# Performance work log

Hardware: AMD Instinct MI355X
Metric: run time of the kernel (lower is better)

The kernel has to match this reference:

```python
import math
import jax
import jax.numpy as jnp
from jax import lax

D_MODEL = 1024
BATCH = 32
SEQ = 2048
DEPTH = 4

GRID_W = 64
CTX_LEN = 256
N_MIXERS = 4
EPS = 1e-6
ROPE_THETA = 10000.0
Q_BLOCK = 128
NEG_INF = -1e30

MLA_HEADS = 16
MLA_NOPE = 64
MLA_ROPE = 32
MLA_QK = MLA_NOPE + MLA_ROPE
MLA_V = 64
MLA_Q_LORA = 384
MLA_KV_LORA = 256

S5_GROUP = 16
S5_GROUPS = D_MODEL // S5_GROUP
S5_STATE = 64
S5_DT_MIN = 1e-3
S5_DT_MAX = 1e-1

NA_HEADS = 16
NA_HEAD_DIM = D_MODEL // NA_HEADS
NA_WIN_H = 8
NA_WIN_W = 16

GQA_HEADS = 8
GQA_KV_HEADS = 2
GQA_HEAD_DIM = D_MODEL // GQA_HEADS

FFN_HIDDEN = -(-(8 * D_MODEL) // (3 * 256)) * 256


def rmsnorm(x, g):
    xf = x.astype(jnp.float32)
    y = xf * lax.rsqrt(jnp.mean(xf * xf, axis=-1, keepdims=True) + EPS)
    return (y * g.astype(jnp.float32)).astype(x.dtype)


def modulate(x, g, shift, scale):
    return rmsnorm(x, g) * (1 + scale) + shift


def ada_terms(cvec, w, b):
    m = jax.nn.silu(cvec) @ w + b
    return jnp.split(m[..., None, :], 6, axis=-1)


def swiglu(h, w_in, w_out):
    a, b = jnp.split(h @ w_in, 2, axis=-1)
    return (jax.nn.silu(a) * b) @ w_out


def axial_rope_tables(n_tokens, rot_dim):
    t = jnp.arange(n_tokens, dtype=jnp.int32)
    axis_dim = rot_dim // 2
    inv_freq = ROPE_THETA ** (-jnp.arange(0, axis_dim, 2, dtype=jnp.float32) / axis_dim)

    def table(pos):
        ang = pos.astype(jnp.float32)[:, None] * inv_freq[None, :]
        return jnp.cos(ang), jnp.sin(ang)

    return table(t // GRID_W), table(t % GRID_W)


def rotate_pairs(x, cos, sin):
    d2 = x.shape[-1] // 2
    x1, x2 = x[..., :d2], x[..., d2:]
    c, s = cos[:, None, :], sin[:, None, :]
    return jnp.concatenate([x1 * c - x2 * s, x1 * s + x2 * c], axis=-1).astype(x.dtype)


def apply_axial_rope(x, tables):
    (cos_r, sin_r), (cos_c, sin_c) = tables
    half = x.shape[-1] // 2
    return jnp.concatenate([rotate_pairs(x[..., :half], cos_r, sin_r),
                            rotate_pairs(x[..., half:], cos_c, sin_c)], axis=-1)


def ctx_attention(q, k, v):
    B, C, H, dk = q.shape
    Hk = k.shape[2]
    qg = q.reshape(B, C, Hk, H // Hk, dk)
    s = jnp.einsum('bqkgd,bnkd->bkgqn', qg, k).astype(jnp.float32) * (dk ** -0.5)
    p = jax.nn.softmax(s, axis=-1).astype(v.dtype)
    o = jnp.einsum('bkgqn,bnkd->bqkgd', p, v)
    return o.reshape(B, C, H, v.shape[-1])


def latent_attention(q, kc, vc, kl, vl):
    B, S, H, dk = q.shape
    Hk = kl.shape[2]
    G = H // Hk
    dv = vl.shape[-1]
    k = jnp.concatenate([kc, kl], axis=1)
    v = jnp.concatenate([vc, vl], axis=1)
    nb = S // Q_BLOCK
    qb = q.reshape(B, nb, Q_BLOCK, Hk, G, dk).transpose(1, 0, 2, 3, 4, 5)
    scale = dk ** -0.5

    def one_block(qi):
        s = jnp.einsum('bqkgd,bnkd->bkgqn', qi, k).astype(jnp.float32) * scale
        p = jax.nn.softmax(s, axis=-1).astype(v.dtype)
        return jnp.einsum('bkgqn,bnkd->bqkgd', p, v)

    o = lax.map(one_block, qb)
    return o.transpose(1, 0, 2, 3, 4, 5).reshape(B, S, H, dv)


def qk_normed_qkv(h, w_qkv, n_q, n_kv, dh, g_qn, g_kn, tables, need_q):
    B, L, _ = h.shape
    q_cols = n_q * dh
    if need_q:
        z = h @ w_qkv
        q = rmsnorm(z[..., :q_cols].reshape(B, L, n_q, dh), g_qn)
        kv = z[..., q_cols:]
    else:
        q = None
        kv = h @ w_qkv[:, q_cols:]
    k = rmsnorm(kv[..., :n_kv * dh].reshape(B, L, n_kv, dh), g_kn)
    v = kv[..., n_kv * dh:].reshape(B, L, n_kv, dh)
    if tables is not None:
        k = apply_axial_rope(k, tables)
        if need_q:
            q = apply_axial_rope(q, tables)
    return q, k, v


def mla_queries(h, w_in, g_q, w_uq, g_qn, tables):
    B, L, _ = h.shape
    cq = rmsnorm(h @ w_in[:, :MLA_Q_LORA], g_q)
    q = rmsnorm((cq @ w_uq).reshape(B, L, MLA_HEADS, MLA_QK), g_qn)
    if tables is not None:
        q = jnp.concatenate([q[..., :MLA_NOPE], apply_axial_rope(q[..., MLA_NOPE:], tables)], axis=-1)
    return q


def mla_keys_values(h, w_in, g_kv, w_ukv, g_kn, tables):
    B, L, _ = h.shape
    z = h @ w_in[:, MLA_Q_LORA:]
    ckv = rmsnorm(z[..., :MLA_KV_LORA], g_kv)
    k_rope = jnp.broadcast_to(z[..., None, MLA_KV_LORA:], (B, L, MLA_HEADS, MLA_ROPE))
    kv = (ckv @ w_ukv).reshape(B, L, MLA_HEADS, MLA_NOPE + MLA_V)
    k = rmsnorm(jnp.concatenate([kv[..., :MLA_NOPE], k_rope], axis=-1), g_kn)
    if tables is not None:
        k = jnp.concatenate([k[..., :MLA_NOPE], apply_axial_rope(k[..., MLA_NOPE:], tables)], axis=-1)
    return k, kv[..., MLA_NOPE:]


def mla_mixer(hc, hl, w_in, g_q, g_kv, w_uq, w_ukv, g_qn, g_kn, w_o, tables, ctx_out):
    B, S, _ = hl.shape
    kc, vc = mla_keys_values(hc, w_in, g_kv, w_ukv, g_kn, None)
    kl, vl = mla_keys_values(hl, w_in, g_kv, w_ukv, g_kn, tables)
    ql = mla_queries(hl, w_in, g_q, w_uq, g_qn, tables)
    yl = latent_attention(ql, kc, vc, kl, vl).reshape(B, S, MLA_HEADS * MLA_V) @ w_o
    yc = None
    if ctx_out:
        qc = mla_queries(hc, w_in, g_q, w_uq, g_qn, None)
        yc = ctx_attention(qc, kc, vc).reshape(B, hc.shape[1], MLA_HEADS * MLA_V) @ w_o
    return yc, yl


def s5_discretise(a_re, a_im, log_dt, b_re, b_im):
    f32 = jnp.float32
    a_re, a_im = a_re.astype(f32), a_im.astype(f32)
    b_re, b_im = b_re.astype(f32), b_im.astype(f32)
    dt = jnp.exp(log_dt.astype(f32))[:, None]
    mag = jnp.exp(dt * a_re)
    ab_re = mag * jnp.cos(dt * a_im)
    ab_im = mag * jnp.sin(dt * a_im)
    den = a_re * a_re + a_im * a_im
    nr = ab_re - 1.0
    f_re = (nr * a_re + ab_im * a_im) / den
    f_im = (ab_im * a_re - nr * a_im) / den
    bb_re = f_re[..., None] * b_re - f_im[..., None] * b_im
    bb_im = f_re[..., None] * b_im + f_im[..., None] * b_re
    return ab_re, ab_im, bb_re, bb_im


def complex_affine_combine(e1, e2):
    a1r, a1i, b1r, b1i = e1
    a2r, a2i, b2r, b2i = e2
    return (a2r * a1r - a2i * a1i, a2r * a1i + a2i * a1r,
            a2r * b1r - a2i * b1i + b2r, a2r * b1i + a2i * b1r + b2i)


def s5_scan(ab_re, ab_im, bu_re, bu_im, reverse):
    L = bu_re.shape[1]
    a_re = jnp.broadcast_to(ab_re, (1, L) + ab_re.shape)
    a_im = jnp.broadcast_to(ab_im, (1, L) + ab_im.shape)
    _, _, h_re, h_im = lax.associative_scan(complex_affine_combine, (a_re, a_im, bu_re, bu_im),
                                            reverse=reverse, axis=1)
    return h_re, h_im


def s5_drive(u, bb_re, bb_im):
    return (jnp.einsum('blgc,gpc->blgp', u, bb_re), jnp.einsum('blgc,gpc->blgp', u, bb_im))


def s5_readout(h_re, h_im, c_re, c_im):
    return jnp.einsum('blgp,gcp->blgc', h_re, c_re) - jnp.einsum('blgp,gcp->blgc', h_im, c_im)


def s5_glu(y, w_glu):
    g = jax.nn.gelu(y)
    a, b = jnp.split(g @ w_glu, 2, axis=-1)
    return a * jax.nn.sigmoid(b)


def s5_mixer(hc, hl, a_re, a_im, log_dt, b_re, b_im, c_re, c_im, d_skip, w_glu, ctx_out):
    f32 = jnp.float32
    B, S, D = hl.shape
    C = hc.shape[1]
    uc = hc.astype(f32).reshape(B, C, S5_GROUPS, S5_GROUP)
    ul = hl.astype(f32).reshape(B, S, S5_GROUPS, S5_GROUP)
    yl = d_skip.astype(f32) * hl.astype(f32)
    yc = d_skip.astype(f32) * hc.astype(f32) if ctx_out else None
    for direction in range(2):
        reverse = direction == 1
        ab_re, ab_im, bb_re, bb_im = s5_discretise(a_re[direction], a_im[direction], log_dt[direction],
                                                   b_re[direction], b_im[direction])
        cr, ci = c_re[direction].astype(f32), c_im[direction].astype(f32)
        bc_re, bc_im = s5_drive(uc, bb_re, bb_im)
        sc_re, sc_im = s5_scan(ab_re, ab_im, bc_re, bc_im, reverse)
        edge_c = 0 if reverse else C - 1
        h0_re, h0_im = sc_re[:, edge_c], sc_im[:, edge_c]
        bl_re, bl_im = s5_drive(ul, bb_re, bb_im)
        edge_l = S - 1 if reverse else 0
        bl_re = bl_re.at[:, edge_l].add(ab_re * h0_re - ab_im * h0_im)
        bl_im = bl_im.at[:, edge_l].add(ab_re * h0_im + ab_im * h0_re)
        sl_re, sl_im = s5_scan(ab_re, ab_im, bl_re, bl_im, reverse)
        yl = yl + s5_readout(sl_re, sl_im, cr, ci).reshape(B, S, D)
        if ctx_out:
            yc = yc + s5_readout(sc_re, sc_im, cr, ci).reshape(B, C, D)
    out_l = s5_glu(yl.astype(hl.dtype), w_glu)
    out_c = s5_glu(yc.astype(hc.dtype), w_glu) if ctx_out else None
    return out_c, out_l


def na_mixer(hc, hl, w_qkv, g_qn, g_kn, rpb, w_o, ctx_out):
    B, S, _ = hl.shape
    rows = S // GRID_W
    kh = min(NA_WIN_H, rows)
    qc, kc, vc = qk_normed_qkv(hc, w_qkv, NA_HEADS, NA_HEADS, NA_HEAD_DIM, g_qn, g_kn, None, ctx_out)
    ql, kl, vl = qk_normed_qkv(hl, w_qkv, NA_HEADS, NA_HEADS, NA_HEAD_DIM, g_qn, g_kn, None, True)
    grid = (B, rows, GRID_W, NA_HEADS, NA_HEAD_DIM)
    q_grid, k_grid, v_grid = ql.reshape(grid), kl.reshape(grid), vl.reshape(grid)
    j = jnp.arange(GRID_W)
    col_start = jnp.clip(j - NA_WIN_W // 2, 0, GRID_W - NA_WIN_W)
    col_ok = (j[None, :] >= col_start[:, None]) & (j[None, :] < col_start[:, None] + NA_WIN_W)
    col_idx = jnp.clip(j[None, :] - j[:, None] + NA_WIN_W - 1, 0, 2 * NA_WIN_W - 2)
    key_ok = jnp.broadcast_to(col_ok[:, None, :], (GRID_W, kh, GRID_W)).reshape(GRID_W, kh * GRID_W)
# ... rest of the reference not shown
```

## Files before the change

### kernel.hip

```cpp
#include <hip/hip_runtime.h>
#include <hip/hip_cooperative_groups.h>
#include <cstdio>
#include <cstring>
namespace cg = cooperative_groups;

#define DI __device__ __forceinline__
#define LAS __attribute__((address_space(3)))
typedef unsigned short bf16_t;
typedef short bf16x8 __attribute__((ext_vector_type(8)));
typedef short s16x4 __attribute__((ext_vector_type(4)));
typedef float f32x4 __attribute__((ext_vector_type(4)));
typedef float f32x16 __attribute__((ext_vector_type(16)));
typedef unsigned u32x4 __attribute__((ext_vector_type(4)));
typedef unsigned u32x2 __attribute__((ext_vector_type(2)));
typedef __bf16 bf2_t __attribute__((ext_vector_type(2)));
typedef float f2_t __attribute__((ext_vector_type(2)));

constexpr int NB = 32, SEQ = 2048, CTXL = 256, TT = 2304, NR = NB * TT, DM = 1024, FH = 2816;
constexpr float EPS = 1e-6f, LOG2E = 1.4426950408889634f, L2_10000 = 13.287712379549449f;
constexpr int LDS_BYTES = 133120 + 64;

enum { I_X, I_C, I_CTX, I_CCTX, I_ADAW, I_ADAB, I_NMIX, I_NFFN, I_FWIN, I_FWOUT,
       I_MWIN, I_MGQ, I_MGKV, I_MWUQ, I_MWUKV, I_MGQN, I_MGKN, I_MWO,
       I_SARE, I_SAIM, I_SLDT, I_SBRE, I_SBIM, I_SCRE, I_SCIM, I_SD, I_SWGLU,
       I_NWQKV, I_NGQN, I_NGKN, I_NRPB, I_NWO, I_GWQKV, I_GGQN, I_GGKN, I_GWO, N_IN };

constexpr size_t SZ_WFI = (size_t)5632 * 1024 * 2, SZ_WFO = (size_t)1024 * 2816 * 2;
constexpr size_t OFF_WFI = 0;
constexpr size_t OFF_WFO = OFF_WFI + 4 * SZ_WFI;
constexpr size_t OFF_WMI = OFF_WFO + 4 * SZ_WFO;
constexpr size_t OFF_WUQ = OFF_WMI + (size_t)768 * 1024 * 2;
constexpr size_t OFF_WUKV = OFF_WUQ + (size_t)1536 * 384 * 2;
constexpr size_t OFF_WMO = OFF_WUKV + (size_t)2048 * 256 * 2;
constexpr size_t OFF_WGLU = OFF_WMO + (size_t)1024 * 1024 * 2;
constexpr size_t OFF_WNQ = OFF_WGLU + (size_t)2048 * 1024 * 2;
constexpr size_t OFF_WNO = OFF_WNQ + (size_t)3072 * 1024 * 2;
constexpr size_t OFF_WGQ = OFF_WNO + (size_t)1024 * 1024 * 2;
constexpr size_t OFF_WGO = OFF_WGQ + (size_t)1536 * 1024 * 2;
constexpr size_t OFF_ADA = OFF_WGO + (size_t)1024 * 1024 * 2;
constexpr size_t OFF_XC = OFF_ADA + (size_t)4 * 33 * 6144 * 4;
constexpr size_t OFF_HB = OFF_XC + (size_t)NB * CTXL * 1024 * 4;
constexpr size_t OFF_BIG = OFF_HB + (size_t)NR * 1024 * 2;
constexpr size_t OFF_KV = OFF_BIG;
constexpr size_t OFF_QB = OFF_KV + (size_t)NR * 2560 * 2;
constexpr size_t OFF_Z = OFF_QB + (size_t)NR * 1536 * 2;
constexpr size_t OFF_BAR = OFF_Z + (size_t)NR * 768 * 2;
constexpr size_t WS_NEED = OFF_BAR + 16384;

struct Params {
    const float* in[N_IN];
    float* out;
    unsigned char* ws;
    int ph_lo, ph_hi;
};

DI unsigned pk_bf16(float a, float b) { f2_t v = {a, b}; bf2_t r = __builtin_convertvector(v, bf2_t); return __builtin_bit_cast(unsigned, r); }
DI float bf_lo(unsigned u) { return __uint_as_float(u << 16); }
DI float bf_hi(unsigned u) { return __uint_as_float(u & 0xffff0000u); }
DI float wsum(float v) {
#pragma unroll
    for (int o = 32; o > 0; o >>= 1) v += __shfl_xor(v, o);
    return v;
}
DI int otid() { int t = threadIdx.x; asm volatile("" : "+v"(t)); return t; }
DI int obid() { int b = blockIdx.x; asm volatile("" : "+s"(b)); return b; }
DI int clampi(int v, int lo, int hi) { return v < lo ? lo : (v > hi ? hi : v); }
DI float fexp2(float x) { return __builtin_amdgcn_exp2f(x); }
DI float frcp(float x) { return __builtin_amdgcn_rcpf(x); }
DI float silu_f(float a) { return a * frcp(1.f + __expf(-a)); }
DI float sigmoid_f(float a) { return frcp(1.f + __expf(-a)); }
DI float gelu_tanh(float y) {
    const float z = 0.7978845608028654f * (y + 0.044715f * y * y * y);
    const float t = 1.f - 2.f * frcp(__expf(2.f * z) + 1.f);
    return 0.5f * y * (1.f + t);
}
DI void unpack8(const u32x4 u, float* f) {
#pragma unroll
    for (int i = 0; i < 4; ++i) { f[2 * i] = bf_lo(u[i]); f[2 * i + 1] = bf_hi(u[i]); }
}
DI u32x4 pack8(const float* f) { return (u32x4){pk_bf16(f[0], f[1]), pk_bf16(f[2], f[3]), pk_bf16(f[4], f[5]), pk_bf16(f[6], f[7])}; }

namespace pg8 {
constexpr int BM = 256, BK = 64, HALF = 128, HTB = HALF * BK * 2, NXCD = 8, WGM = 8;
DI int lds_byte(int r, int c) { const int st = (r >> 4) * 2 + (c >> 5), rr = r & 15, cc = c & 31, ob = rr * 64 + cc * 2; return st * 1024 + (ob ^ (((ob >> 9) & 1) << 5)); }
DI void stage_rc(int b, int& R, int& C) { const int st = b / 1024, sb = b % 1024, swz = sb ^ (((sb >> 9) & 1) << 5); R = (st >> 1) * 16 + swz / 64; C = (st & 1) * 32 + (swz % 64) / 2; }
DI int perm32(int rho) { const int n = rho >> 4, i = rho & 15; return 8 * (i >> 2) + 4 * n + (i & 3); }
struct Unit { int pm, pn; };
struct Gemm { const bf16_t* A; const bf16_t* Bt; int M, N, K, lda; };
struct Order {
    int nM, nN, nwg, G, c, skip;
    DI void init(int N, int G_, int c_, int skipctx) { skip = skipctx; nM = skipctx ? 256 : 288; nN = N / BM; nwg = nM * nN; G = G_; c = c_; }
    DI bool next(int i, Unit& u) const {
        const long L = (long)i * G + c; if (L >= nwg) return false;
        int wgid = (int)L; { const int q = nwg / NXCD, r = nwg % NXCD, xcd = wgid % NXCD, off = wgid / NXCD; wgid = (xcd < r ? xcd * (q + 1) : r * (q + 1) + (xcd - r) * q) + off; }
        const int nig = WGM * nN, gid = wgid / nig, fm = gid * WGM, gsz = (nM - fm) < WGM ? (nM - fm) : WGM;
        int pm = fm + ((wgid % nig) % gsz); u.pn = (wgid % nig) / gsz;
        if (skip) pm = pm + (pm >> 3) + 1;
        u.pm = pm; return true;
    }
};

DI float* tile_res_base(float* lat, float* xc, int pm) { const int bb = pm / 9, sub = pm - bb * 9; return sub == 0 ? xc + ((size_t)bb * CTXL << 10) : lat + ((size_t)(bb * SEQ + (sub - 1) * 256) << 10); }
DI int tile_ada_row(int pm) { const int bb = pm / 9, sub = pm - bb * 9; return sub == 0 ? 32 : bb; }

struct EpiStore {
    static constexpr bool PERM = true;
    bf16_t* O; int ldc; int remap;
    DI void operator()(const f32x4 (&acc)[2][2][4][2], const Unit& u, int wr, int wc, int fr, int fq) const {
        const int row0 = u.pm * BM + wr * 64 + fr, col0 = u.pn * BM + wc * 32 + 8 * fq;
#pragma unroll
        for (int ai = 0; ai < 2; ++ai)
#pragma unroll
            for (int m = 0; m < 4; ++m) {
                bf16_t* rowp = O + (size_t)(row0 + ai * HALF + m * 16) * ldc;
#pragma unroll
                for (int bj = 0; bj < 2; ++bj) {
                    const int c = col0 + bj * HALF; const int cc = remap ? (c >> 7) * 160 + (c & 127) : c;
                    const f32x4 v0 = acc[ai][bj][m][0], v1 = acc[ai][bj][m][1];
                    *(u32x4*)(rowp + cc) = (u32x4){pk_bf16(v0[0], v0[1]), pk_bf16(v0[2], v0[3]), pk_bf16(v1[0], v1[1]), pk_bf16(v1[2], v1[3])};
                }
            }
    }
};
struct EpiSwiglu {
    static constexpr bool PERM = true;
    bf16_t* O; int ldc;
    DI void operator()(const f32x4 (&acc)[2][2][4][2], const Unit& u, int wr, int wc, int fr, int fq) const {
        const int row0 = u.pm * BM + wr * 64 + fr, col0 = u.pn * HALF + wc * 32 + 8 * fq;
#pragma unroll
        for (int ai = 0; ai < 2; ++ai)
#pragma unroll
            for (int m = 0; m < 4; ++m) {
                float v[8];
#pragma unroll
                for (int n = 0; n < 2; ++n)
#pragma unroll
                    for (int i = 0; i < 4; ++i) v[n * 4 + i] = silu_f(acc[ai][0][m][n][i]) * acc[ai][1][m][n][i];
                *(u32x4*)(O + (size_t)(row0 + ai * HALF + m * 16) * ldc + col0) = pack8(v);
            }
    }
};
struct EpiGluRes {
    static constexpr bool PERM = true;
    float* lat; float* xc; const float* ada; int gidx;
    DI void operator()(const f32x4 (&acc)[2][2][4][2], const Unit& u, int wr, int wc, int fr, int fq) const {
        float* base = tile_res_base(lat, xc, u.pm);
        const float* gate = ada + (size_t)tile_ada_row(u.pm) * 6144 + gidx * 1024;
        const int col0 = u.pn * HALF + wc * 32 + 8 * fq;
        const f32x4 g0 = *(const f32x4*)(gate + col0), g1 = *(const f32x4*)(gate + col0 + 4);
#pragma unroll
        for (int ai = 0; ai < 2; ++ai)
#pragma unroll
            for (int m = 0; m < 4; ++m) {
                float* rp = base + ((size_t)(ai * HALF + wr * 64 + m * 16 + fr) << 10) + col0;
                f32x4 x0 = *(f32x4*)rp, x1 = *(f32x4*)(rp + 4);
#pragma unroll
                for (int i = 0; i < 4; ++i) {
                    x0[i] += g0[i] * (acc[ai][0][m][0][i] * sigmoid_f(acc[ai][1][m][0][i]));
                    x1[i] += g1[i] * (acc[ai][0][m][1][i] * sigmoid_f(acc[ai][1][m][1][i]));
                }
                *(f32x4*)rp = x0; *(f32x4*)(rp + 4) = x1;
            }
    }
};
struct EpiRes {
    static constexpr bool PERM = false;
    float* lat; float* xc; const float* ada; int gidx; const float* lat_in; const float* xc_in;
    DI void operator()(const f32x4 (&acc)[2][2][4][2], const Unit& u, int wr, int wc, int fr, int fq) const {
        float* base = tile_res_base(lat, xc, u.pm);
        const float* base_in = tile_res_base((float*)lat_in, (float*)xc_in, u.pm);
        const float* gate = ada + (size_t)tile_ada_row(u.pm) * 6144 + gidx * 1024;
        const int col0 = u.pn * BM + wc * 32 + 4 * fq;
        f32x4 gv[2][2];
#pragma unroll
        for (int bj = 0; bj < 2; ++bj)
#pragma unroll
            for (int n = 0; n < 2; ++n) gv[bj][n] = *(const f32x4*)(gate + col0 + bj * HALF + n * 16);
#pragma unroll
        for (int ai = 0; ai < 2; ++ai)
#pragma unroll
            for (int m = 0; m < 4; ++m) {
                float* rp = base + ((size_t)(ai * HALF + wr * 64 + m * 16 + fr) << 10) + col0;
                const float* rpi = base_in + ((size_t)(ai * HALF + wr * 64 + m * 16 + fr) << 10) + col0;
#pragma unroll
                for (int bj = 0; bj < 2; ++bj)
#pragma unroll
                    for (int n = 0; n < 2; ++n) {
                        f32x4 x = *(const f32x4*)(rpi + bj * HALF + n * 16);
                        x += gv[bj][n] * acc[ai][bj][m][n];
                        *(f32x4*)(rp + bj * HALF + n * 16) = x;
                    }
            }
    }
};

template <class Epi>
DI void gemm_phase(LAS unsigned char* lds, const Gemm g, const Order& S, const Epi& E) {
    const int TIDX = otid(); const int BIDX = obid(); (void)TIDX; (void)BIDX;
    const int tid = TIDX, wid = __builtin_amdgcn_readfirstlane(tid >> 6), lane = tid & 63, wr = wid >> 2, wc = wid & 3, fr = lane & 15, fq = lane >> 4;
    const int K = g.K, nt = K / BK;
    unsigned voffA[2], voffB[2];
#pragma unroll
// ... 15 lines not shown
#define PG8_WAIT_V(n) asm volatile("s_waitcnt vmcnt(" #n ")" ::: "memory")
#define PG8_WAIT_L(n) asm volatile("s_waitcnt lgkmcnt(" #n ")" ::: "memory")
#define PG8_BAR __builtin_amdgcn_s_barrier()
#define PG8_SCHED __builtin_amdgcn_sched_barrier(0)
    Unit cur, nxt; int ui = 0;
    if (!S.next(0, cur)) return;
    f32x4 acc[2][2][4][2];
#pragma unroll
    for (int a = 0; a < 2; ++a)
#pragma unroll
        for (int b = 0; b < 2; ++b)
#pragma unroll
            for (int m = 0; m < 4; ++m)
#pragma unroll
                for (int n = 0; n < 2; ++n) acc[a][b][m][n] = (f32x4){0.f, 0.f, 0.f, 0.f};
    bf16x8 At[4][2], B0[2][2], B1[2][2];
    const char* cA = (const char*)g.A + (size_t)cur.pm * tstepA; const char* cB = (const char*)g.Bt + (size_t)cur.pn * tstep;
    PG8_STAGE(PG8_SB(0, 0), cB, voffB); PG8_STAGE(PG8_SA(0, 0), cA, voffA); PG8_STAGE(PG8_SB(0, 1), cB + hstep, voffB); PG8_STAGE(PG8_SA(0, 1), cA + hstepA, voffA);
    if (wr == 1) PG8_BAR;
    PG8_WAIT_V(4); PG8_BAR;
    PG8_STAGE(PG8_SB(1, 0), cB + kstep, voffB); PG8_STAGE(PG8_SA(1, 0), cA + kstep, voffA); PG8_STAGE(PG8_SB(1, 1), cB + hstep + kstep, voffB);
    PG8_WAIT_V(6); PG8_BAR;
    for (;;) {
        const bool has_next = S.next(ui + 1, nxt);
        const char* nA = has_next ? (const char*)g.A + (size_t)nxt.pm * tstepA : cA; const char* nB = has_next ? (const char*)g.Bt + (size_t)nxt.pn * tstep : cB;
        for (int t = 0; t < nt; t += 2) {
            const bool last = (t == nt - 2);
            const char* a1 = cA + (size_t)(t + 1) * kstep;
            const char* a2 = last ? nA : cA + (size_t)(t + 2) * kstep; const char* b2 = last ? nB : cB + (size_t)(t + 2) * kstep;
            const char* a3 = a2 + kstep; const char* b3 = b2 + kstep;
            PG8_LDB(B0, 0, 0); PG8_SCHED; PG8_LDA(At, 0, 0); PG8_STAGE(PG8_SA(1, 1), a1 + hstepA, voffA);
            PG8_WAIT_L(8); PG8_BAR; PG8_WAIT_L(0); PG8_MMA(0, 0, At, B0); PG8_BAR; PG8_SCHED;
            PG8_LDB(B1, 0, 1); PG8_STAGE(PG8_SB(0, 0), b2, voffB);
            PG8_BAR; PG8_WAIT_L(0); PG8_MMA(0, 1, At, B1); PG8_BAR;
            PG8_LDA(At, 0, 1); PG8_STAGE(PG8_SA(0, 0), a2, voffA);
            PG8_BAR; PG8_WAIT_L(0); PG8_MMA(1, 0, At, B0); PG8_BAR; PG8_SCHED;
            PG8_STAGE(PG8_SB(0, 1), b2 + hstep, voffB);
            PG8_WAIT_V(6); PG8_BAR; PG8_MMA(1, 1, At, B1); PG8_BAR;
            PG8_LDB(B0, 1, 0); PG8_SCHED; PG8_LDA(At, 1, 0); PG8_STAGE(PG8_SA(0, 1), a2 + hstepA, voffA);
            PG8_WAIT_L(8); PG8_BAR; PG8_WAIT_L(0); PG8_MMA(0, 0, At, B0); PG8_BAR; PG8_SCHED;
            PG8_LDB(B1, 1, 1); PG8_STAGE(PG8_SB(1, 0), b3, voffB);
            PG8_BAR; PG8_WAIT_L(0); PG8_MMA(0, 1, At, B1); PG8_BAR;
            PG8_LDA(At, 1, 1); PG8_STAGE(PG8_SA(1, 0), a3, voffA);
            PG8_BAR; PG8_WAIT_L(0); PG8_MMA(1, 0, At, B0); PG8_BAR; PG8_SCHED;
            PG8_STAGE(PG8_SB(1, 1), b3 + hstep, voffB);
            PG8_WAIT_V(6); PG8_BAR; PG8_MMA(1, 1, At, B1); PG8_BAR;
        }
        E(acc, cur, wr, wc, fr, fq);
        if (!has_next) break;
#pragma unroll
        for (int a = 0; a < 2; ++a)
#pragma unroll
            for (int b = 0; b < 2; ++b)
#pragma unroll
                for (int m = 0; m < 4; ++m)
#pragma unroll
                    for (int n = 0; n < 2; ++n) acc[a][b][m][n] = (f32x4){0.f, 0.f, 0.f, 0.f};
        cur = nxt; cA = nA; cB = nB; ++ui;
    }
    PG8_WAIT_V(0);
    if (wr == 0) PG8_BAR;
    PG8_BAR;
#undef PG8_SA
#undef PG8_SB
#undef PG8_STAGE
#undef PG8_LDA
#undef PG8_LDB
#undef PG8_MMA
#undef PG8_WAIT_V
#undef PG8_WAIT_L
#undef PG8_BAR
#undef PG8_SCHED
}
}

template <class Epi>
DI void run_gemm(LAS unsigned char* lds, const bf16_t* A, int lda, const bf16_t* Bt, int N, int K, int skipctx, const Epi& E) {
    const int BIDX = obid();
    pg8::Order S; S.init(N, (int)gridDim.x, BIDX, skipctx);
    pg8::Gemm g{A, Bt, NR, N, K, lda};
    pg8::gemm_phase<Epi>(lds, g, S, E);
}

struct WDesc { const float* src; bf16_t* dst; int K, N, Nout, half; const float* kscale; };
DI WDesc wdesc_of(const Params& p, int m) {
    unsigned char* ws = p.ws;
    if (m < 4) return WDesc{p.in[I_FWIN] + (size_t)m * 1024 * 5632, (bf16_t*)(ws + OFF_WFI + m * SZ_WFI), 1024, 5632, 5632, 2816, nullptr};
    if (m < 8) return WDesc{p.in[I_FWOUT] + (size_t)(m - 4) * 2816 * 1024, (bf16_t*)(ws + OFF_WFO + (m - 4) * SZ_WFO), 2816, 1024, 1024, 0, nullptr};
    switch (m) {
        case 8: return WDesc{p.in[I_MWIN], (bf16_t*)(ws + OFF_WMI), 1024, 672, 768, 0, nullptr};
        case 9: return WDesc{p.in[I_MWUQ], (bf16_t*)(ws + OFF_WUQ), 384, 1536, 1536, 0, p.in[I_MGQ]};
        case 10: return WDesc{p.in[I_MWUKV], (bf16_t*)(ws + OFF_WUKV), 256, 2048, 2048, 0, p.in[I_MGKV]};
        case 11: return WDesc{p.in[I_MWO], (bf16_t*)(ws + OFF_WMO), 1024, 1024, 1024, 0, nullptr};
        case 12: return WDesc{p.in[I_SWGLU], (bf16_t*)(ws + OFF_WGLU), 1024, 2048, 2048, 1024, nullptr};
        case 13: return WDesc{p.in[I_NWQKV], (bf16_t*)(ws + OFF_WNQ), 1024, 3072, 3072, 0, nullptr};
        case 14: return WDesc{p.in[I_NWO], (bf16_t*)(ws + OFF_WNO), 1024, 1024, 1024, 0, nullptr};
        case 15: return WDesc{p.in[I_GWQKV], (bf16_t*)(ws + OFF_WGQ), 1024, 1536, 1536, 0, nullptr};
        default: return WDesc{p.in[I_GWO], (bf16_t*)(ws + OFF_WGO), 1024, 1024, 1024, 0, nullptr};
    }
}
DI void prep_tile(LAS float* tile, const WDesc w, int tidx, int lane) {
    const int ntk = w.K / 64;
    const int kt = tidx % ntk, nt = tidx / ntk;
    const int n0 = nt * 64;
    int scol = n0;
    if (w.half) { const int t256 = n0 >> 8, ww = n0 & 255; scol = (ww >= 128 ? w.half : 0) + t256 * 128 + (ww & 127); }
    const int c4 = (lane & 15) * 4;
    f32x4 v[16];
#pragma unroll
    for (int i = 0; i < 16; ++i) {
        const int r = (lane >> 4) + 4 * i;
        v[i] = (f32x4){0.f, 0.f, 0.f, 0.f};
        if (scol + c4 < w.N) v[i] = *(const f32x4*)(w.src + (size_t)(kt * 64 + r) * w.N + scol + c4);
    }
#pragma unroll
    for (int i = 0; i < 16; ++i) {
        const int r = (lane >> 4) + 4 * i;
        f32x4 x = v[i];
        if (w.kscale) x *= w.kscale[kt * 64 + r];
#pragma unroll
        for (int j = 0; j < 4; ++j) tile[r * 65 + c4 + j] = x[j];
    }
    bf16_t* d = w.dst + (size_t)(n0 + lane) * w.K + kt * 64;
#pragma unroll
    for (int q = 0; q < 8; ++q) {
        float f[8];
#pragma unroll
        for (int k = 0; k < 8; ++k) f[k] = tile[(q * 8 + k) * 65 + lane];
        *(u32x4*)(d + q * 8) = pack8(f);
    }
}

DI void ada_item(const Params& p, float* ADA, int item, int lane) {
    const int layer = item / 192, n0 = (item - layer * 192) * 32;
    const int r = lane & 31, kh = lane >> 5;
    const float* W = p.in[I_ADAW] + (size_t)layer * 1024 * 6144 + n0 + r;
    const float* cb = p.in[I_C] + r * 1024 + kh * 8;
    const float* cc = p.in[I_CCTX] + kh * 8;
    f32x16 acc;
#pragma unroll
    for (int i = 0; i < 16; ++i) acc[i] = 0.f;
    float accc = 0.f;
    for (int k0 = 0; k0 < 1024; k0 += 32) {
        float wv[16], cv[16], xv[16];
#pragma unroll
        for (int h2 = 0; h2 < 2; ++h2) {
            const f32x4 c0 = *(const f32x4*)(cb + k0 + h2 * 16), c1 = *(const f32x4*)(cb + k0 + h2 * 16 + 4);
            const f32x4 x0 = *(const f32x4*)(cc + k0 + h2 * 16), x1 = *(const f32x4*)(cc + k0 + h2 * 16 + 4);
#pragma unroll
            for (int u = 0; u < 4; ++u) { cv[h2 * 8 + u] = c0[u]; cv[h2 * 8 + 4 + u] = c1[u]; xv[h2 * 8 + u] = x0[u]; xv[h2 * 8 + 4 + u] = x1[u]; }
#pragma unroll
            for (int u = 0; u < 8; ++u) wv[h2 * 8 + u] = W[(size_t)(k0 + h2 * 16 + kh * 8 + u) * 6144];
        }
#pragma unroll
        for (int u = 0; u < 16; ++u) {
            acc = __builtin_amdgcn_mfma_f32_32x32x2f32(silu_f(cv[u]), wv[u], acc, 0, 0, 0);
            accc += silu_f(xv[u]) * wv[u];
        }
    }
    accc += __shfl_xor(accc, 32);
    const float bias = p.in[I_ADAB][layer * 6144 + n0 + r];
#pragma unroll
    for (int i = 0; i < 16; ++i) {
        const int v = (i & 3) + 8 * (i >> 2) + 4 * kh;
        ADA[((size_t)layer * 33 + v) * 6144 + n0 + r] = acc[i] + bias;
    }
    if (kh == 0) ADA[((size_t)layer * 33 + 32) * 6144 + n0 + r] = accc + bias;
}

DI void phase0(LAS unsigned char* lds, const Params& p, float* ADA, unsigned* counter) {
    const int TIDX = otid();
    const int wave = __builtin_amdgcn_readfirstlane(TIDX >> 6), lane = TIDX & 63;
    LAS float* tile = (LAS float*)(lds + wave * 16640);
    constexpr int NADA = 4 * 192;
    for (;;) {
        int item = 0;
        if (lane == 0) item = (int)atomicAdd(counter, 1u);
        item = __builtin_amdgcn_readfirstlane(item);
        if (item < NADA) { ada_item(p, ADA, item, lane); continue; }
        int t = item - NADA, m = 0;
        bool found = false;
        for (m = 0; m < 17; ++m) {
            const WDesc w = wdesc_of(p, m);
            const int nt = (w.K / 64) * (w.Nout / 64);
            if (t < nt) { prep_tile(tile, w, t, lane); found = true; break; }
            t -= nt;
        }
        if (!found) break;
    }
}

DI void norm_phase(const float* lat_in, const float* ctx_in, float* lat_out, float* ctx_out, bool copy, const float* g,
                   const float* ada, int shidx, bf16_t* H, bool skipctx) {
    const int TIDX = otid(); const int BIDX = obid(); (void)TIDX; (void)BIDX;
    const int wave = TIDX >> 6, lane = TIDX & 63;
    for (int row = BIDX * 8 + wave; row < NR; row += gridDim.x * 8) {
// ... 453 lines not shown
        unsigned* bar = b.bar;
        __builtin_amdgcn_s_waitcnt(0);
        unsigned nloc = b.st[0], nx = b.st[1];
        if (nloc == 0u) { xcd_barrier_complete(bar, b.x, nloc, nx); b.st[0] = nloc; b.st[1] = nx; }
        const unsigned old = xb_add(&bar[XB_XSUB(b.x)], 1u);
        const unsigned gen = old / nloc;
        if (old + 1u == (gen + 1u) * nloc) {
            __builtin_amdgcn_fence(__ATOMIC_RELEASE, "agent");
            asm volatile("s_waitcnt vmcnt(0)" ::: "memory");
            const unsigned og = xb_add(&bar[XB_TOP], 1u);
            const unsigned tg = og / nx;
            if (og + 1u == (tg + 1u) * nx) xb_add(&bar[XB_TOPGEN], 1u);
            else XB_SPIN(xb_ld(&bar[XB_TOPGEN]) == tg, bar);
            __builtin_amdgcn_fence(__ATOMIC_ACQUIRE, "agent");
            xb_add(&bar[XB_XGEN(b.x)], 1u);
            asm volatile("s_waitcnt vmcnt(0)" ::: "memory");
        } else {
            XB_SPIN(xb_ld(&bar[XB_XGEN(b.x)]) == gen, bar);
            __builtin_amdgcn_fence(__ATOMIC_ACQUIRE, "agent");
            asm volatile("s_waitcnt vmcnt(0)" ::: "memory");
        }
    }
    __syncthreads();
}

__global__ void __launch_bounds__(512, 2) mega(const Params p) {
    extern __shared__ __attribute__((aligned(16))) unsigned char shm[];
    LAS unsigned char* lds = (LAS unsigned char*)shm;
    cg::grid_group grid = cg::this_grid();
    LAS unsigned* xbst = (LAS unsigned*)(lds + 133120);
    if (threadIdx.x < 4) xbst[threadIdx.x] = 0u;
    __syncthreads();
    const XcdBarrier xb = xcd_barrier_post((unsigned*)(p.ws + OFF_BAR), (volatile LAS unsigned*)xbst);
    unsigned char* ws = p.ws;
    float* ADA = (float*)(ws + OFF_ADA);
    float* XC = (float*)(ws + OFF_XC);
    bf16_t* HB = (bf16_t*)(ws + OFF_HB);
    float* LAT = p.out;
    int pid = 0;
#define PH_BEGIN if (pid >= p.ph_lo && pid < p.ph_hi) {
#define PH_END if (pid + 1 < p.ph_hi) { if (pid == 0) grid.sync(); else xcd_barrier(xb); } } ++pid;

    PH_BEGIN
    {
        phase0(lds, p, ADA, (unsigned*)(ws + OFF_BAR + 14336));
    }
    PH_END

    for (int layer = 0; layer < 4; ++layer) {
        const float* ada = ADA + (size_t)layer * 33 * 6144;
        const int last = layer == 3;
        PH_BEGIN
        norm_phase(layer == 0 ? p.in[I_X] : LAT, layer == 0 ? p.in[I_CTX] : XC, LAT, XC, false, p.in[I_NMIX] + layer * 1024, ada, 0, HB, false);
        PH_END
        if (layer == 0) {
            bf16_t* Z = (bf16_t*)(ws + OFF_Z); bf16_t* KV = (bf16_t*)(ws + OFF_KV); bf16_t* QB = (bf16_t*)(ws + OFF_QB);
            PH_BEGIN
            run_gemm(lds, HB, 1024, (const bf16_t*)(ws + OFF_WMI), 768, 1024, 0, pg8::EpiStore{Z, 768, 0});
            PH_END
            PH_BEGIN
            run_gemm(lds, Z, 768, (const bf16_t*)(ws + OFF_WUQ), 1536, 384, 0, pg8::EpiStore{QB, 1536, 0});
            run_gemm(lds, Z + 384, 768, (const bf16_t*)(ws + OFF_WUKV), 2048, 256, 0, pg8::EpiStore{KV, 2560, 1});
            PH_END
            PH_BEGIN
            mla_r2(QB, KV, Z, p.in[I_MGQN], p.in[I_MGKN]);
            PH_END
            PH_BEGIN
            attn_phase<96, 64, 0>(lds, AttnArgs{QB, KV, KV + 96, HB, 1536, 96, 2560, 160, 2560, 160, 16, 0, 1, nullptr, 0.10206207261596575f * LOG2E});
            PH_END
            PH_BEGIN
            run_gemm(lds, HB, 1024, (const bf16_t*)(ws + OFF_WMO), 1024, 1024, 0, pg8::EpiRes{LAT, XC, ada, 2, p.in[I_X], p.in[I_CTX]});
            PH_END
        } else if (layer == 1) {
            bf16_t* YF = (bf16_t*)(ws + OFF_BIG);
            PH_BEGIN
            s5_scan_phase(lds, p, HB, YF);
            PH_END
            PH_BEGIN
            run_gemm(lds, HB, 1024, (const bf16_t*)(ws + OFF_WGLU), 2048, 1024, 0, pg8::EpiGluRes{LAT, XC, ada, 2});
            PH_END
        } else if (layer == 2) {
            bf16_t* QKV = (bf16_t*)(ws + OFF_BIG);
            PH_BEGIN
            run_gemm(lds, HB, 1024, (const bf16_t*)(ws + OFF_WNQ), 3072, 1024, 0, pg8::EpiStore{QKV, 3072, 0});
            PH_END
            PH_BEGIN
            headnorm_phase<64, 4, 0>(QKV, 3072, 16, 1024, 16, p.in[I_NGQN], p.in[I_NGKN]);
            PH_END
            PH_BEGIN
            attn_phase<64, 64, 1>(lds, AttnArgs{QKV, QKV + 1024, QKV + 2048, HB, 3072, 64, 3072, 64, 3072, 64, 16, 0, 1, p.in[I_NRPB], 0.125f * LOG2E});
            PH_END
            PH_BEGIN
            run_gemm(lds, HB, 1024, (const bf16_t*)(ws + OFF_WNO), 1024, 1024, 0, pg8::EpiRes{LAT, XC, ada, 2, LAT, XC});
            PH_END
        } else {
            bf16_t* QKV = (bf16_t*)(ws + OFF_BIG);
            PH_BEGIN
            run_gemm(lds, HB, 1024, (const bf16_t*)(ws + OFF_WGQ), 1536, 1024, 0, pg8::EpiStore{QKV, 1536, 0});
            PH_END
            PH_BEGIN
            headnorm_phase<128, 8, 1>(QKV, 1536, 8, 1024, 2, p.in[I_GGQN], p.in[I_GGKN]);
            PH_END
            PH_BEGIN
            attn_phase<128, 128, 0>(lds, AttnArgs{QKV, QKV + 1024, QKV + 1280, HB, 1536, 128, 1536, 128, 1536, 128, 8, 2, 0, nullptr, 0.08838834764831845f * LOG2E});
            PH_END
            PH_BEGIN
            run_gemm(lds, HB, 1024, (const bf16_t*)(ws + OFF_WGO), 1024, 1024, 1, pg8::EpiRes{LAT, XC, ada, 2, LAT, XC});
            PH_END
        }
        bf16_t* ACT = (bf16_t*)(ws + OFF_BIG);
        PH_BEGIN
        norm_phase(LAT, XC, LAT, XC, false, p.in[I_NFFN] + layer * 1024, ada, 3, HB, last);
        PH_END
        PH_BEGIN
        run_gemm(lds, HB, 1024, (const bf16_t*)(ws + OFF_WFI + layer * SZ_WFI), 5632, 1024, last, pg8::EpiSwiglu{ACT, FH});
        PH_END
        PH_BEGIN
        run_gemm(lds, ACT, 2816, (const bf16_t*)(ws + OFF_WFO + layer * SZ_WFO), 1024, 2816, last, pg8::EpiRes{LAT, XC, ada, 5, LAT, XC});
        PH_END
    }
}

extern "C" void kernel_launch(void* const* d_in, const int* in_sizes, int n_in, void* d_out, int out_size, void* d_ws, size_t ws_size, hipStream_t stream) {
    static int grid_blocks = 0;
    if (!grid_blocks) {
        hipFuncSetAttribute((const void*)mega, hipFuncAttributeMaxDynamicSharedMemorySize, LDS_BYTES);
        int dev = 0, cus = 0, per_cu = 0;
        hipGetDevice(&dev);
        hipDeviceGetAttribute(&cus, hipDeviceAttributeMultiprocessorCount, dev);
        hipOccupancyMaxActiveBlocksPerMultiprocessor(&per_cu, mega, 512, LDS_BYTES);
        if (per_cu < 1) per_cu = 1;
        grid_blocks = cus * 1;
    }
    if (ws_size < WS_NEED) fprintf(stderr, "workspace too small: %zu < %zu\n", ws_size, (size_t)WS_NEED);
    Params p; memset(&p, 0, sizeof(p));
    for (int i = 0; i < N_IN; ++i) p.in[i] = (const float*)d_in[i];
    p.out = (float*)d_out; p.ws = (unsigned char*)d_ws; p.ph_lo = 0; p.ph_hi = 1000;
    hipMemsetAsync((unsigned char*)d_ws + OFF_BAR, 0, 16384, stream);
    void* args[] = {&p};
    hipError_t e = hipLaunchCooperativeKernel((const void*)mega, dim3(grid_blocks), dim3(512), args, LDS_BYTES, stream);
    if (e != hipSuccess) fprintf(stderr, "cooperative launch failed: %s (grid %d)\n", hipGetErrorString(e), grid_blocks);
}
```

Measured before the change: 12.02 ms.

## Fuse QK head RMSNorm and axial RoPE into QKV GEMM epilogues

Replaces the separate headnorm phases for the neighbourhood-attention and GQA layers with GEMM epilogues. These compute per-head sums of squares via shuffles and a small LDS exchange across waves, then apply the norm gain (and 2-D rotary for GQA latent rows) before storing bf16. The GQA QKV weight columns are permuted at prep time so rotary pairs land in adjacent lanes. This removes one full read/write pass over the QKV buffer and one grid-wide phase barrier per affected layer. In exchange it adds 8 KB of LDS, an extra block barrier inside the epilogue, and transcendental work inside the GEMM.

```diff
diff --git a/kernel.hip b/kernel.hip
--- a/kernel.hip
+++ b/kernel.hip
@@ -18,7 +18,7 @@
 
 constexpr int NB = 32, SEQ = 2048, CTXL = 256, TT = 2304, NR = NB * TT, DM = 1024, FH = 2816;
 constexpr float EPS = 1e-6f, LOG2E = 1.4426950408889634f, L2_10000 = 13.287712379549449f;
-constexpr int LDS_BYTES = 133120 + 64;
+constexpr int LDS_BYTES = 133120 + 64 + 8192;
 
 enum { I_X, I_C, I_CTX, I_CCTX, I_ADAW, I_ADAB, I_NMIX, I_NFFN, I_FWIN, I_FWOUT,
        I_MWIN, I_MGQ, I_MGKV, I_MWUQ, I_MWUKV, I_MGQN, I_MGKN, I_MWO,
@@ -64,6 +64,7 @@
 }
 DI int otid() { int t = threadIdx.x; asm volatile("" : "+v"(t)); return t; }
 DI int obid() { int b = blockIdx.x; asm volatile("" : "+s"(b)); return b; }
+DI int gqa_dim_of_pos(int pos) { return (pos >> 6) * 64 + ((pos & 63) >> 1) + 32 * (pos & 1); }
 DI int clampi(int v, int lo, int hi) { return v < lo ? lo : (v > hi ? hi : v); }
 DI float fexp2(float x) { return __builtin_amdgcn_exp2f(x); }
 DI float frcp(float x) { return __builtin_amdgcn_rcpf(x); }
@@ -118,6 +119,123 @@
                     const int c = col0 + bj * HALF; const int cc = remap ? (c >> 7) * 160 + (c & 127) : c;
                     const f32x4 v0 = acc[ai][bj][m][0], v1 = acc[ai][bj][m][1];
                     *(u32x4*)(rowp + cc) = (u32x4){pk_bf16(v0[0], v0[1]), pk_bf16(v0[2], v0[3]), pk_bf16(v1[0], v1[1]), pk_bf16(v1[2], v1[3])};
+                }
+            }
+    }
+};
+struct EpiStoreHN64 {
+    static constexpr bool PERM = true;
+    bf16_t* O; int ldc; const float* gq; const float* gk; LAS float* X;
+    DI void operator()(const f32x4 (&acc)[2][2][4][2], const Unit& u, int wr, int wc, int fr, int fq) const {
+        const int wid = wr * 4 + wc;
+        const int kind = u.pn < 4 ? 0 : (u.pn < 8 ? 1 : 2);
+        float part[2][2][4];
+#pragma unroll
+        for (int ai = 0; ai < 2; ++ai)
+#pragma unroll
+            for (int bj = 0; bj < 2; ++bj)
+#pragma unroll
+                for (int m = 0; m < 4; ++m) {
+                    float ss = 0.f;
+#pragma unroll
+                    for (int n = 0; n < 2; ++n)
+#pragma unroll
+                        for (int i = 0; i < 4; ++i) ss += acc[ai][bj][m][n][i] * acc[ai][bj][m][n][i];
+                    ss += __shfl_xor(ss, 16); ss += __shfl_xor(ss, 32);
+                    part[ai][bj][m] = ss;
+                    if (fq == 0) X[(wid * 16 + ai * 8 + bj * 4 + m) * 16 + fr] = ss;
+                }
+        asm volatile("s_waitcnt lgkmcnt(0)" ::: "memory");
+        __builtin_amdgcn_s_barrier();
+        asm volatile("" ::: "memory");
+        const float* g = kind == 0 ? gq : gk;
+        const int gc0 = 32 * (wc & 1) + 8 * fq;
+        float gv[8];
+#pragma unroll
+        for (int i = 0; i < 8; ++i) gv[i] = g[gc0 + i];
+        const int row0 = u.pm * BM + wr * 64 + fr, col0 = u.pn * BM + wc * 32 + 8 * fq;
+#pragma unroll
+        for (int ai = 0; ai < 2; ++ai)
+#pragma unroll
+            for (int m = 0; m < 4; ++m) {
+                bf16_t* rowp = O + (size_t)(row0 + ai * HALF + m * 16) * ldc;
+#pragma unroll
+                for (int bj = 0; bj < 2; ++bj) {
+                    const float tot = part[ai][bj][m] + X[((wid ^ 1) * 16 + ai * 8 + bj * 4 + m) * 16 + fr];
+                    const float r = rsqrtf(tot * (1.f / 64.f) + EPS);
+                    float v[8];
+#pragma unroll
+                    for (int n = 0; n < 2; ++n)
+#pragma unroll
+                        for (int i = 0; i < 4; ++i) v[n * 4 + i] = kind == 2 ? acc[ai][bj][m][n][i] : acc[ai][bj][m][n][i] * r * gv[n * 4 + i];
+                    *(u32x4*)(rowp + col0 + bj * HALF) = pack8(v);
+                }
+            }
+    }
+};
+struct EpiStoreHN128 {
+    static constexpr bool PERM = true;
+    bf16_t* O; int ldc; const float* gq; const float* gk; LAS float* X;
+    DI void operator()(const f32x4 (&acc)[2][2][4][2], const Unit& u, int wr, int wc, int fr, int fq) const {
+        const int wid = wr * 4 + wc;
+        const int kind = u.pn < 4 ? 0 : (u.pn < 5 ? 1 : 2);
+        float part[2][2][4];
+#pragma unroll
+        for (int ai = 0; ai < 2; ++ai)
+#pragma unroll
+            for (int bj = 0; bj < 2; ++bj)
+#pragma unroll
+                for (int m = 0; m < 4; ++m) {
+                    float ss = 0.f;
+#pragma unroll
+                    for (int n = 0; n < 2; ++n)
+#pragma unroll
+                        for (int i = 0; i < 4; ++i) ss += acc[ai][bj][m][n][i] * acc[ai][bj][m][n][i];
+                    ss += __shfl_xor(ss, 16); ss += __shfl_xor(ss, 32);
+                    part[ai][bj][m] = ss;
+                    if (fq == 0) X[(wid * 16 + ai * 8 + bj * 4 + m) * 16 + fr] = ss;
+                }
+        asm volatile("s_waitcnt lgkmcnt(0)" ::: "memory");
+        __builtin_amdgcn_s_barrier();
+        asm volatile("" ::: "memory");
+        const float* g = kind == 0 ? gq : gk;
+        const int pos0 = 32 * wc + 8 * fq;
+        float gv[8];
+#pragma unroll
+        for (int i = 0; i < 8; ++i) gv[i] = g[gqa_dim_of_pos(pos0 + i)];
+        const int axis = wc >> 1, f0 = 16 * (wc & 1) + 4 * fq;
+        float invf[4];
+#pragma unroll
+        for (int j = 0; j < 4; ++j) invf[j] = fexp2(-(float)(f0 + j) * (L2_10000 / 32.f));
+        const int bb = u.pm / 9, sub = u.pm - bb * 9;
+        const bool latent = sub != 0;
+        const int row0 = u.pm * BM + wr * 64 + fr, col0 = u.pn * BM + wc * 32 + 8 * fq;
+        const int wb = wr * 4;
+#pragma unroll
+        for (int ai = 0; ai < 2; ++ai)
+#pragma unroll
+            for (int m = 0; m < 4; ++m) {
+                bf16_t* rowp = O + (size_t)(row0 + ai * HALF + m * 16) * ldc;
+                const int sidx = (sub - 1) * 256 + ai * HALF + wr * 64 + m * 16 + fr;
+                const float posv = (float)(axis ? (sidx & 63) : (sidx >> 6));
+                float cs[4], sn[4];
+#pragma unroll
+                for (int j = 0; j < 4; ++j) { const float ang = posv * invf[j]; cs[j] = __cosf(ang); sn[j] = __sinf(ang); }
+#pragma unroll
+                for (int bj = 0; bj < 2; ++bj) {
+                    const int cb = ai * 8 + bj * 4 + m;
+                    const float tot = X[((wb + 0) * 16 + cb) * 16 + fr] + X[((wb + 1) * 16 + cb) * 16 + fr] + X[((wb + 2) * 16 + cb) * 16 + fr] + X[((wb + 3) * 16 + cb) * 16 + fr];
+                    const float r = rsqrtf(tot * (1.f / 128.f) + EPS);
+                    float v[8];
+#pragma unroll
+                    for (int n = 0; n < 2; ++n)
+#pragma unroll
+                        for (int i = 0; i < 4; ++i) v[n * 4 + i] = kind == 2 ? acc[ai][bj][m][n][i] : acc[ai][bj][m][n][i] * r * gv[n * 4 + i];
+                    if (kind != 2 && latent) {
+#pragma unroll
+                        for (int j = 0; j < 4; ++j) { const float x1 = v[2 * j], x2 = v[2 * j + 1]; v[2 * j] = x1 * cs[j] - x2 * sn[j]; v[2 * j + 1] = x1 * sn[j] + x2 * cs[j]; }
+                    }
+                    *(u32x4*)(rowp + col0 + bj * HALF) = pack8(v);
                 }
             }
     }
@@ -299,21 +417,22 @@
     pg8::gemm_phase<Epi>(lds, g, S, E);
 }
 
-struct WDesc { const float* src; bf16_t* dst; int K, N, Nout, half; const float* kscale; };
+struct WDesc { const float* src; bf16_t* dst; int K, N, Nout, half; const float* kscale; int perm; };
+
 DI WDesc wdesc_of(const Params& p, int m) {
     unsigned char* ws = p.ws;
-    if (m < 4) return WDesc{p.in[I_FWIN] + (size_t)m * 1024 * 5632, (bf16_t*)(ws + OFF_WFI + m * SZ_WFI), 1024, 5632, 5632, 2816, nullptr};
-    if (m < 8) return WDesc{p.in[I_FWOUT] + (size_t)(m - 4) * 2816 * 1024, (bf16_t*)(ws + OFF_WFO + (m - 4) * SZ_WFO), 2816, 1024, 1024, 0, nullptr};
+    if (m < 4) return WDesc{p.in[I_FWIN] + (size_t)m * 1024 * 5632, (bf16_t*)(ws + OFF_WFI + m * SZ_WFI), 1024, 5632, 5632, 2816, nullptr, 0};
+    if (m < 8) return WDesc{p.in[I_FWOUT] + (size_t)(m - 4) * 2816 * 1024, (bf16_t*)(ws + OFF_WFO + (m - 4) * SZ_WFO), 2816, 1024, 1024, 0, nullptr, 0};
     switch (m) {
-        case 8: return WDesc{p.in[I_MWIN], (bf16_t*)(ws + OFF_WMI), 1024, 672, 768, 0, nullptr};
-        case 9: return WDesc{p.in[I_MWUQ], (bf16_t*)(ws + OFF_WUQ), 384, 1536, 1536, 0, p.in[I_MGQ]};
-        case 10: return WDesc{p.in[I_MWUKV], (bf16_t*)(ws + OFF_WUKV), 256, 2048, 2048, 0, p.in[I_MGKV]};
-        case 11: return WDesc{p.in[I_MWO], (bf16_t*)(ws + OFF_WMO), 1024, 1024, 1024, 0, nullptr};
-        case 12: return WDesc{p.in[I_SWGLU], (bf16_t*)(ws + OFF_WGLU), 1024, 2048, 2048, 1024, nullptr};
-        case 13: return WDesc{p.in[I_NWQKV], (bf16_t*)(ws + OFF_WNQ), 1024, 3072, 3072, 0, nullptr};
-        case 14: return WDesc{p.in[I_NWO], (bf16_t*)(ws + OFF_WNO), 1024, 1024, 1024, 0, nullptr};
-        case 15: return WDesc{p.in[I_GWQKV], (bf16_t*)(ws + OFF_WGQ), 1024, 1536, 1536, 0, nullptr};
-        default: return WDesc{p.in[I_GWO], (bf16_t*)(ws + OFF_WGO), 1024, 1024, 1024, 0, nullptr};
+        case 8: return WDesc{p.in[I_MWIN], (bf16_t*)(ws + OFF_WMI), 1024, 672, 768, 0, nullptr, 0};
+        case 9: return WDesc{p.in[I_MWUQ], (bf16_t*)(ws + OFF_WUQ), 384, 1536, 1536, 0, p.in[I_MGQ], 0};
+        case 10: return WDesc{p.in[I_MWUKV], (bf16_t*)(ws + OFF_WUKV), 256, 2048, 2048, 0, p.in[I_MGKV], 0};
+        case 11: return WDesc{p.in[I_MWO], (bf16_t*)(ws + OFF_WMO), 1024, 1024, 1024, 0, nullptr, 0};
+        case 12: return WDesc{p.in[I_SWGLU], (bf16_t*)(ws + OFF_WGLU), 1024, 2048, 2048, 1024, nullptr, 0};
+        case 13: return WDesc{p.in[I_NWQKV], (bf16_t*)(ws + OFF_WNQ), 1024, 3072, 3072, 0, nullptr, 0};
+        case 14: return WDesc{p.in[I_NWO], (bf16_t*)(ws + OFF_WNO), 1024, 1024, 1024, 0, nullptr, 0};
+        case 15: return WDesc{p.in[I_GWQKV], (bf16_t*)(ws + OFF_WGQ), 1024, 1536, 1536, 0, nullptr, 1};
+        default: return WDesc{p.in[I_GWO], (bf16_t*)(ws + OFF_WGO), 1024, 1024, 1024, 0, nullptr, 0};
     }
 }
 DI void prep_tile(LAS float* tile, const WDesc w, int tidx, int lane) {
@@ -328,7 +447,11 @@
     for (int i = 0; i < 16; ++i) {
         const int r = (lane >> 4) + 4 * i;
         v[i] = (f32x4){0.f, 0.f, 0.f, 0.f};
-        if (scol + c4 < w.N) v[i] = *(const f32x4*)(w.src + (size_t)(kt * 64 + r) * w.N + scol + c4);
+        if (w.perm && n0 < 1280) {
+            const float* rp = w.src + (size_t)(kt * 64 + r) * w.N + (n0 & ~127);
+#pragma unroll
+            for (int j = 0; j < 4; ++j) v[i][j] = rp[gqa_dim_of_pos((n0 & 127) + c4 + j)];
+        } else if (scol + c4 < w.N) v[i] = *(const f32x4*)(w.src + (size_t)(kt * 64 + r) * w.N + scol + c4);
     }
 #pragma unroll
     for (int i = 0; i < 16; ++i) {
@@ -948,10 +1071,7 @@
         } else if (layer == 2) {
             bf16_t* QKV = (bf16_t*)(ws + OFF_BIG);
             PH_BEGIN
-            run_gemm(lds, HB, 1024, (const bf16_t*)(ws + OFF_WNQ), 3072, 1024, 0, pg8::EpiStore{QKV, 3072, 0});
-            PH_END
-            PH_BEGIN
-            headnorm_phase<64, 4, 0>(QKV, 3072, 16, 1024, 16, p.in[I_NGQN], p.in[I_NGKN]);
+            run_gemm(lds, HB, 1024, (const bf16_t*)(ws + OFF_WNQ), 3072, 1024, 0, pg8::EpiStoreHN64{QKV, 3072, p.in[I_NGQN], p.in[I_NGKN], (LAS float*)(lds + 133120 + 64)});
             PH_END
             PH_BEGIN
             attn_phase<64, 64, 1>(lds, AttnArgs{QKV, QKV + 1024, QKV + 2048, HB, 3072, 64, 3072, 64, 3072, 64, 16, 0, 1, p.in[I_NRPB], 0.125f * LOG2E});
@@ -962,10 +1082,7 @@
         } else {
             bf16_t* QKV = (bf16_t*)(ws + OFF_BIG);
             PH_BEGIN
-            run_gemm(lds, HB, 1024, (const bf16_t*)(ws + OFF_WGQ), 1536, 1024, 0, pg8::EpiStore{QKV, 1536, 0});
-            PH_END
-            PH_BEGIN
-            headnorm_phase<128, 8, 1>(QKV, 1536, 8, 1024, 2, p.in[I_GGQN], p.in[I_GGKN]);
+            run_gemm(lds, HB, 1024, (const bf16_t*)(ws + OFF_WGQ), 1536, 1024, 0, pg8::EpiStoreHN128{QKV, 1536, p.in[I_GGQN], p.in[I_GGKN], (LAS float*)(lds + 133120 + 64)});
             PH_END
             PH_BEGIN
             attn_phase<128, 128, 0>(lds, AttnArgs{QKV, QKV + 1024, QKV + 1280, HB, 1536, 128, 1536, 128, 1536, 128, 8, 2, 0, nullptr, 0.08838834764831845f * LOG2E});
```

New measurement: 11.80 ms. Within noise of the previous version (-1.8%).
